# Kernel tuning notes

Hardware: AMD Instinct MI355X
Metric: run time of the kernel (lower is better)

## Reference

```python
"""Hybrid bidirectional encoder trunk: DEPTH interleaved pre-RMSNorm residual layers.
Layer i uses token mixer (i mod 3) alone:
  A = dense bidirectional grouped-query attention with per-head RMS-normalised q/k and
      2-D axial rotary positions (row = t // GRID_W, column = t % GRID_W), swept in 128-query blocks;
  B = LongNet-style mixture of centred dilated sliding windows (head groups with (window, dilation)
      = (128,1), (512,4), (2048,16)), keys gathered by stride, ALiBi distance penalty, group outputs
      weighted by their softmax denominators;
  C = +-128 windowed grouped-query attention with ALiBi and a learned per-head sink logit, banded blocks.
Every layer is followed by a squared-ReLU MLP (hidden 4*D_MODEL). One final RMSNorm.
Input x: (BATCH, SEQ, D_MODEL) float32. Output: (BATCH, SEQ, D_MODEL).
"""
import jax
import jax.numpy as jnp
from jax import lax

D_MODEL = 1024
BATCH = 8
SEQ = 4096
DEPTH = 4

N_MIXERS = 3
HEAD_DIM = 64
BLOCK_Q = 128
GRID_W = 64
RMS_EPS = 1e-6
D_FF = 4 * D_MODEL
A_HEADS = D_MODEL // HEAD_DIM
A_KV_HEADS = A_HEADS // 4
ROPE_THETA = 10000.0
B_GROUPS = ((128, 1), (512, 4), (2048, 16))
B_HEADS_PER_GROUP = 6
B_KV_PER_GROUP = 2
C_HEADS = D_MODEL // HEAD_DIM
C_KV_HEADS = C_HEADS // 4
C_WINDOW = 128


def rmsnorm(x, gain):
    xf = x.astype(jnp.float32)
    y = xf * lax.rsqrt(jnp.mean(xf * xf, axis=-1, keepdims=True) + RMS_EPS)
    return (y * gain.astype(jnp.float32)).astype(x.dtype)


def alibi_slopes(n_heads):
    return 2.0 ** (-8.0 * jnp.arange(1, n_heads + 1, dtype=jnp.float32) / n_heads)


def stack_blocks(y, batch, seq):
    y = jnp.moveaxis(y, 0, 1)
    return y.reshape((batch, seq) + y.shape[3:])


def axial_rope_angles(seq):
    rows = seq // GRID_W
    row = jnp.repeat(jnp.arange(rows, dtype=jnp.float32), GRID_W)
    col = jnp.tile(jnp.arange(GRID_W, dtype=jnp.float32), rows)
    axis_dim = HEAD_DIM // 2
    inv_freq = ROPE_THETA ** (-jnp.arange(0, axis_dim, 2, dtype=jnp.float32) / axis_dim)
    return row[:, None] * inv_freq, col[:, None] * inv_freq


def rotate(x, ang):
    shape = (ang.shape[0],) + (1,) * (x.ndim - 3) + (ang.shape[1],)
    cos = jnp.cos(ang).reshape(shape).astype(x.dtype)
    sin = jnp.sin(ang).reshape(shape).astype(x.dtype)
    x1, x2 = jnp.split(x, 2, axis=-1)
    return jnp.concatenate([x1 * cos - x2 * sin, x2 * cos + x1 * sin], axis=-1)


def axial_rope(x, ang_row, ang_col):
    half = HEAD_DIM // 2
    return jnp.concatenate([rotate(x[..., :half], ang_row), rotate(x[..., half:], ang_col)], axis=-1)


def mixer_a(h, w_qkv, q_gain, k_gain, w_o):
    b, s, _ = h.shape
    rep = A_HEADS // A_KV_HEADS
    qkv = h @ w_qkv
    q, k, v = jnp.split(qkv, [A_HEADS * HEAD_DIM, (A_HEADS + A_KV_HEADS) * HEAD_DIM], axis=-1)
    q = rmsnorm(q.reshape(b, s, A_KV_HEADS, rep, HEAD_DIM), q_gain)
    k = rmsnorm(k.reshape(b, s, A_KV_HEADS, HEAD_DIM), k_gain)
    v = v.reshape(b, s, A_KV_HEADS, HEAD_DIM)
    ang_row, ang_col = axial_rope_angles(s)
    q = axial_rope(q, ang_row, ang_col) * (HEAD_DIM ** -0.5)
    k = axial_rope(k, ang_row, ang_col)

    def block(i):
        qb = lax.dynamic_slice_in_dim(q, i * BLOCK_Q, BLOCK_Q, axis=1)
        sc = jnp.einsum('bqhgd,bkhd->bhgqk', qb, k).astype(jnp.float32)
        p = jax.nn.softmax(sc, axis=-1).astype(v.dtype)
        o = jnp.einsum('bhgqk,bkhd->bqhgd', p, v)
        return o.reshape(b, BLOCK_Q, A_HEADS * HEAD_DIM)

    o = stack_blocks(lax.map(block, jnp.arange(s // BLOCK_Q)), b, s)
    return o @ w_o


def mixer_b(h, w_qkv, w_o):
    b, s, _ = h.shape
    n_g = len(B_GROUPS)
    rep = B_HEADS_PER_GROUP // B_KV_PER_GROUP
    nq = n_g * B_HEADS_PER_GROUP * HEAD_DIM
    nk = n_g * B_KV_PER_GROUP * HEAD_DIM
    qkv = h @ w_qkv
    q, k, v = jnp.split(qkv, [nq, nq + nk], axis=-1)
    q = q.reshape(b, s, n_g, B_KV_PER_GROUP, rep, HEAD_DIM) * (HEAD_DIM ** -0.5)
    k = k.reshape(b, s, n_g, B_KV_PER_GROUP, HEAD_DIM)
    v = v.reshape(b, s, n_g, B_KV_PER_GROUP, HEAD_DIM)
    slopes = alibi_slopes(n_g * B_HEADS_PER_GROUP).reshape(n_g, B_KV_PER_GROUP, rep)
    outs, lses = [], []
    for g, (window, dil) in enumerate(B_GROUPS):
        n_side = (window // 2) // dil
        offs = jnp.arange(-n_side, n_side + 1) * dil
        bias = -slopes[g][:, :, None, None] * jnp.abs(offs).astype(jnp.float32)
        qg, kg, vg = q[:, :, g], k[:, :, g], v[:, :, g]

        def block(i, qg=qg, kg=kg, vg=vg, offs=offs, bias=bias):
            start = i * BLOCK_Q
            idx = start + jnp.arange(BLOCK_Q)[:, None] + offs[None, :]
            valid = (idx >= 0) & (idx < s)
            idx = jnp.clip(idx, 0, s - 1)
            kb = jnp.take(kg, idx, axis=1)
            vb = jnp.take(vg, idx, axis=1)
            qb = lax.dynamic_slice_in_dim(qg, start, BLOCK_Q, axis=1)
            sc = jnp.einsum('bqhgd,bqnhd->bhgqn', qb, kb).astype(jnp.float32) + bias
            sc = jnp.where(valid, sc, -jnp.inf)
            m = jnp.max(sc, axis=-1, keepdims=True)
            p = jnp.exp(sc - m)
            den = jnp.sum(p, axis=-1, keepdims=True)
            o = jnp.einsum('bhgqn,bqnhd->bqhgd', (p / den).astype(vb.dtype), vb)
            lse = (m + jnp.log(den))[..., 0].transpose(0, 3, 1, 2)
            return o, lse

        o_g, lse_g = lax.map(block, jnp.arange(s // BLOCK_Q))
        outs.append(stack_blocks(o_g, b, s))
        lses.append(stack_blocks(lse_g, b, s))
    alpha = jax.nn.softmax(jnp.stack(lses, axis=2), axis=2)
    o = jnp.stack(outs, axis=2) * alpha[..., None].astype(h.dtype)
    return o.reshape(b, s, nq) @ w_o


def mixer_c(h, w_qkv, sinks, w_o):
    b, s, _ = h.shape
    rep = C_HEADS // C_KV_HEADS
    span = BLOCK_Q + 2 * C_WINDOW
    qkv = h @ w_qkv
    q, k, v = jnp.split(qkv, [C_HEADS * HEAD_DIM, (C_HEADS + C_KV_HEADS) * HEAD_DIM], axis=-1)
    q = q.reshape(b, s, C_KV_HEADS, rep, HEAD_DIM) * (HEAD_DIM ** -0.5)
    pad = ((0, 0), (C_WINDOW, C_WINDOW), (0, 0), (0, 0))
    kp = jnp.pad(k.reshape(b, s, C_KV_HEADS, HEAD_DIM), pad)
    vp = jnp.pad(v.reshape(b, s, C_KV_HEADS, HEAD_DIM), pad)
    slopes = alibi_slopes(C_HEADS).reshape(C_KV_HEADS, rep)[:, :, None, None]
    sink = sinks.astype(jnp.float32).reshape(1, C_KV_HEADS, rep, 1, 1)

    def block(i):
        start = i * BLOCK_Q
        qb = lax.dynamic_slice_in_dim(q, start, BLOCK_Q, axis=1)
        kb = lax.dynamic_slice_in_dim(kp, start, span, axis=1)
        vb = lax.dynamic_slice_in_dim(vp, start, span, axis=1)
        tq = start + jnp.arange(BLOCK_Q)
        tk = start - C_WINDOW + jnp.arange(span)
        dist = jnp.abs(tk[None, :] - tq[:, None])
        valid = (dist <= C_WINDOW) & (tk[None, :] >= 0) & (tk[None, :] < s)
        sc = jnp.einsum('bqhgd,bkhd->bhgqk', qb, kb).astype(jnp.float32)
        sc = jnp.where(valid, sc - slopes * dist.astype(jnp.float32), -jnp.inf)
        logits = jnp.concatenate([sc, jnp.broadcast_to(sink, sc.shape[:-1] + (1,))], axis=-1)
        p = jax.nn.softmax(logits, axis=-1)[..., :-1].astype(vb.dtype)
        o = jnp.einsum('bhgqk,bkhd->bqhgd', p, vb)
        return o.reshape(b, BLOCK_Q, C_HEADS * HEAD_DIM)

    o = stack_blocks(lax.map(block, jnp.arange(s // BLOCK_Q)), b, s)
    return o @ w_o


def squared_relu_mlp(h, w1, w2):
    u = jax.nn.relu(h @ w1)
    return (u * u) @ w2


def setup_inputs(seed: int = 0) -> dict:
    key = jax.random.key(seed)
    ks = iter(jax.random.split(key, 32))
    kinds = [i % N_MIXERS for i in range(DEPTH)]
    n_a, n_b, n_c = kinds.count(0), kinds.count(1), kinds.count(2)

    def dense(k, shape):
        return jax.random.normal(k, shape, jnp.float32) * (shape[-2] ** -0.5)

    def gain(k, shape):
        return 1.0 + 0.05 * jax.random.normal(k, shape, jnp.float32)

    a_cols = (A_HEADS + 2 * A_KV_HEADS) * HEAD_DIM
    b_q = len(B_GROUPS) * B_HEADS_PER_GROUP * HEAD_DIM
    b_cols = b_q + 2 * len(B_GROUPS) * B_KV_PER_GROUP * HEAD_DIM
    c_cols = (C_HEADS + 2 * C_KV_HEADS) * HEAD_DIM
    return {
        "x": jax.random.normal(next(ks), (BATCH, SEQ, D_MODEL), jnp.float32),
        "attn_norm": gain(next(ks), (DEPTH, D_MODEL)),
        "mlp_norm": gain(next(ks), (DEPTH, D_MODEL)),
        "a_w_qkv": dense(next(ks), (n_a, D_MODEL, a_cols)),
        "a_q_gain": gain(next(ks), (n_a, HEAD_DIM)),
        "a_k_gain": gain(next(ks), (n_a, HEAD_DIM)),
        "a_w_o": dense(next(ks), (n_a, A_HEADS * HEAD_DIM, D_MODEL)),
        "b_w_qkv": dense(next(ks), (n_b, D_MODEL, b_cols)),
        "b_w_o": dense(next(ks), (n_b, b_q, D_MODEL)),
        "c_w_qkv": dense(next(ks), (n_c, D_MODEL, c_cols)),
        "c_sinks": 0.5 * jax.random.normal(next(ks), (n_c, C_HEADS), jnp.float32),
        "c_w_o": dense(next(ks), (n_c, C_HEADS * HEAD_DIM, D_MODEL)),
        "mlp_w1": dense(next(ks), (DEPTH, D_MODEL, D_FF)),
        "mlp_w2": dense(next(ks), (DEPTH, D_FF, D_MODEL)),
        "final_norm": gain(next(ks), (D_MODEL,)),
    }


def reference(x, attn_norm, mlp_norm, a_w_qkv, a_q_gain, a_k_gain, a_w_o, b_w_qkv, b_w_o,
              c_w_qkv, c_sinks, c_w_o, mlp_w1, mlp_w2, final_norm):
    h = x
    used = [0, 0, 0]
    for layer in range(DEPTH):
        kind = layer % N_MIXERS
        j = used[kind]
        used[kind] += 1
        hn = rmsnorm(h, attn_norm[layer])
        if kind == 0:
            mix = mixer_a(hn, a_w_qkv[j], a_q_gain[j], a_k_gain[j], a_w_o[j])
        elif kind == 1:
            mix = mixer_b(hn, b_w_qkv[j], b_w_o[j])
        else:
            mix = mixer_c(hn, c_w_qkv[j], c_sinks[j], c_w_o[j])
        h = h + mix
        h = h + squared_relu_mlp(rmsnorm(h, mlp_norm[layer]), mlp_w1[layer], mlp_w2[layer])
    return rmsnorm(h, final_norm)
```

## Files before the change

### kernel.hip

```cpp
#include <hip/hip_runtime.h>
#include <hip/hip_cooperative_groups.h>
#include <cstdio>
#include <cstdint>
namespace cg = cooperative_groups;

namespace pg8 {
#define PG8_LAS __attribute__((address_space(3)))
typedef unsigned short bf16_t;
typedef short bf16x8 __attribute__((ext_vector_type(8)));
typedef float f32x4 __attribute__((ext_vector_type(4)));
typedef unsigned u32x4 __attribute__((ext_vector_type(4)));
constexpr int BM = 256, BK = 64, HALF = 128, HTB = HALF * BK * 2  , STAGE_BYTES = 8 * HTB, NXCD = 8, WGM = 8;

__host__ __device__ __forceinline__ int lds_byte(int r, int c) { const int st = (r >> 4) * 2 + (c >> 5), rr = r & 15, cc = c & 31, ob = rr * 64 + cc * 2; return st * 1024 + (ob ^ (((ob >> 9) & 1) << 5)); }
__host__ __device__ __forceinline__ void stage_rc(int b, int& R, int& C) { const int st = b / 1024, sb = b % 1024, swz = sb ^ (((sb >> 9) & 1) << 5); R = (st >> 1) * 16 + swz / 64; C = (st & 1) * 32 + (swz % 64) / 2; }
__host__ __device__ __forceinline__ int perm32(int rho) { const int n = rho >> 4, i = rho & 15; return 8 * (i >> 2) + 4 * n + (i & 3); }

struct Unit { int pm, pn; };
struct Gemm { const bf16_t* A; const bf16_t* Bt; int M, N, K; };

struct StaticOrder {
    int nM, nN, nwg, G, c;
    __host__ __device__ void init(int M, int N, int G_, int c_) { nM = M / BM; nN = N / BM; nwg = nM * nN; G = G_; c = c_; }
    __host__ __device__ bool next(int i, Unit& u) const {
// ... 296 lines not shown
        }
        if constexpr (ALIGN_EPI) { if (wr == 0) PG8_BAR; }
        if constexpr (!Epi::AFTER_DRAIN) { E(acc, cur, wr, wc, fr, fq); S.done(cur); }
        if (!has_next) break;
#pragma unroll
        for (int a = 0; a < 2; ++a)
#pragma unroll
            for (int b = 0; b < 2; ++b)
#pragma unroll
                for (int m = 0; m < 4; ++m)
#pragma unroll
                    for (int n = 0; n < 2; ++n) acc[a][b][m][n] = (f32x4){0.f, 0.f, 0.f, 0.f};
        cur = nxt; cA = nA; cB = nB; ++ui;
        if constexpr (ALIGN_EPI) { if (wr == 1) PG8_BAR; }
    }
    PG8_WAIT_V(0);
    if constexpr (!ALIGN_EPI) { if (wr == 0) PG8_BAR; }
    PG8_BAR;
    if constexpr (Epi::AFTER_DRAIN) { E.fused(acc, cur, wr, wc, fr, fq, lds, wid, lane); S.done(cur); }
#undef PG8_SA
#undef PG8_SB
#undef PG8_STAGE
#undef PG8_LDA
#undef PG8_LDB
#undef PG8_MMA
#undef PG8_WAIT_V
#undef PG8_WAIT_L
#undef PG8_BAR
#undef PG8_SCHED
}
}
using namespace pg8;
using pg8::bf16_t; using pg8::bf16x8; using pg8::f32x4; using pg8::u32x4; using pg8::cvt_pk_bf16;
#define LAS __attribute__((address_space(3)))
typedef float f32x16 __attribute__((ext_vector_type(16)));
typedef unsigned u32x2 __attribute__((ext_vector_type(2)));
#define LDS_WAIT() asm volatile("s_waitcnt lgkmcnt(0)" ::: "memory")
typedef float f32x2_t __attribute__((ext_vector_type(2)));
typedef __bf16 bf16x2_t __attribute__((ext_vector_type(2)));
__device__ __forceinline__ unsigned cvtpk_s(float lo, float hi) { f32x2_t v = {lo, hi}; bf16x2_t b = __builtin_convertvector(v, bf16x2_t); return __builtin_bit_cast(unsigned, b); }

constexpr size_t WE_QKV0 = 0, WE_QKV1 = WE_QKV0 + 1536 * 1024, WE_QKV2 = WE_QKV1 + 2048 * 1024, WE_QKV3 = WE_QKV2 + 1536 * 1024;
constexpr size_t WE_WO0 = WE_QKV3 + 1536 * 1024, WE_WO1 = WE_WO0 + 1024 * 1024, WE_WO2 = WE_WO1 + 1024 * 1152, WE_WO3 = WE_WO2 + 1024 * 1024;
constexpr size_t WE_W1 = WE_WO3 + 1024 * 1024, WE_W2 = WE_W1 + 4 * (size_t)4096 * 1024, WE_END = WE_W2 + 4 * (size_t)4096 * 1024;
static_assert(WS_W + WE_END * 2 <= WS_HB, "weights fit");

struct Params { const float* in[15]; float* out; unsigned char* ws; };

__device__ __forceinline__ float wave_sum(float v) {
#pragma unroll
    for (int o = 1; o < 64; o <<= 1) v += __shfl_xor(v, o);
    return v;
}

__device__ __forceinline__ void tr_item(const float* __restrict__ W, int K, int N, int Npad, bf16_t* WT, const float* __restrict__ gain, int mode, int nheads, int nperm, LAS float* scr, int item, int lane) {
    const int nblk = Npad >> 5, kb = item / nblk, nb = item - kb * nblk, k0 = 64 * kb, R0 = 32 * nb;
    int src0 = R0; bool valid = true, perm = false;
    if (mode == 1) { const int pn = R0 >> 8, c = R0 & 255, bj = c >> 7, wc = (c >> 5) & 3, hcol = 4 * pn + wc; valid = hcol < nheads; perm = hcol < nperm; src0 = hcol * 64 + 32 * bj; }
#pragma unroll 8
    for (int i = 0; i < 32; ++i) {
        const int kk = 2 * i + (lane >> 5);
        float w = 0.f;
        if (valid) { w = W[(size_t)(k0 + kk) * N + src0 + (lane & 31)]; if (gain) w *= gain[k0 + kk]; }
        scr[kk * 33 + (lane & 31)] = w;
    }
    LDS_WAIT();
    const int c8 = lane & 7;
#pragma unroll
    for (int jj = 0; jj < 4; ++jj) {
        const int e = (lane >> 3) + 8 * jj;
        const int se = perm ? (16 * ((e >> 2) & 1) + 4 * (e >> 3) + (e & 3)) : e;
        const LAS float* s = scr + (8 * c8) * 33 + se;
        u32x4 o; o.x = cvt_pk_bf16(s[0 * 33], s[1 * 33]); o.y = cvt_pk_bf16(s[2 * 33], s[3 * 33]); o.z = cvt_pk_bf16(s[4 * 33], s[5 * 33]); o.w = cvt_pk_bf16(s[6 * 33], s[7 * 33]);
        *(u32x4*)(WT + (size_t)(R0 + e) * K + k0 + 8 * c8) = o;
    }
    LDS_WAIT();
}

__device__ __forceinline__ void prologue(const Params& p, LAS unsigned char* lds, int gw, int NGW, int wave, int lane) {
    float* ss = (float*)(p.ws + WS_SSP);
    bf16_t* WB = (bf16_t*)(p.ws + WS_W);
    LAS float* scr = (LAS float*)(lds + wave * 16384);
    const float* attn_norm = p.in[1]; const float* mlp_norm = p.in[2];
    constexpr int I_QA = 16 * (1536 / 32), I_QB = 16 * (2048 / 32), I_WO = 16 * 32, I_WOB = 18 * 32, I_W1 = 16 * 128, I_W2 = 64 * 32;
    constexpr int NITEMS = 3 * I_QA + I_QB + 3 * I_WO + I_WOB + 4 * I_W1 + 4 * I_W2;
    for (int it = gw; it < NITEMS; it += NGW) {
        int r = it;
        if (r < I_QA) { tr_item(p.in[3], 1024, 1536, 1536, WB + WE_QKV0, attn_norm + 0 * DM, 1, 24, 20, scr, r, lane); continue; } r -= I_QA;
        if (r < I_QB) { tr_item(p.in[7], 1024, 1920, 2048, WB + WE_QKV1, attn_norm + 1 * DM, 1, 30, 0, scr, r, lane); continue; } r -= I_QB;
        if (r < I_QA) { tr_item(p.in[9], 1024, 1536, 1536, WB + WE_QKV2, attn_norm + 2 * DM, 1, 24, 0, scr, r, lane); continue; } r -= I_QA;
        if (r < I_QA) { tr_item(p.in[3] + (size_t)1024 * 1536, 1024, 1536, 1536, WB + WE_QKV3, attn_norm + 3 * DM, 1, 24, 20, scr, r, lane); continue; } r -= I_QA;
        if (r < I_WO) { tr_item(p.in[6], 1024, 1024, 1024, WB + WE_WO0, nullptr, 0, 0, 0, scr, r, lane); continue; } r -= I_WO;
        if (r < I_WOB) { tr_item(p.in[8], 1152, 1024, 1024, WB + WE_WO1, nullptr, 0, 0, 0, scr, r, lane); continue; } r -= I_WOB;
        if (r < I_WO) { tr_item(p.in[11], 1024, 1024, 1024, WB + WE_WO2, nullptr, 0, 0, 0, scr, r, lane); continue; } r -= I_WO;
        if (r < I_WO) { tr_item(p.in[6] + (size_t)1024 * 1024, 1024, 1024, 1024, WB + WE_WO3, nullptr, 0, 0, 0, scr, r, lane); continue; } r -= I_WO;
        if (r < 4 * I_W1) { const int l = r / I_W1; tr_item(p.in[12] + (size_t)l * 1024 * 4096, 1024, 4096, 4096, WB + WE_W1 + (size_t)l * 4096 * 1024, mlp_norm + l * DM, 0, 0, 0, scr, r - l * I_W1, lane); continue; } r -= 4 * I_W1;
        { const int l = r / I_W2; tr_item(p.in[13] + (size_t)l * 4096 * 1024, 4096, 1024, 1024, WB + WE_W2 + (size_t)l * 4096 * 1024, nullptr, 0, 0, 0, scr, r - l * I_W2, lane); }
    }
    const float* x = p.in[0]; bf16_t* hb = (bf16_t*)(p.ws + WS_HB);
    for (int m = gw; m < MTOK; m += NGW) {
        const f32x4* xr = (const f32x4*)(x + (size_t)m * DM) + lane;
        f32x4 v[4]; float s = 0.f;
#pragma unroll
        for (int j = 0; j < 4; ++j) { v[j] = xr[64 * j]; s += (v[j].x * v[j].x + v[j].y * v[j].y) + (v[j].z * v[j].z + v[j].w * v[j].w); }
        s = wave_sum(s);
        u32x2* o8 = (u32x2*)(hb + (size_t)m * DM) + lane;
#pragma unroll
        for (int j = 0; j < 4; ++j) { u32x2 w; w.x = cvt_pk_bf16(v[j].x, v[j].y); w.y = cvt_pk_bf16(v[j].z, v[j].w); o8[64 * j] = w; }
        if (lane < 16) ss[(size_t)m * 16 + lane] = (lane == 0) ? s : 0.f;
    }
}

constexpr int AT_ROWB = 144, AT_TILEB = 64 * AT_ROWB, AT_BUFB = 2 * AT_TILEB;
template <int MODE> __device__ __forceinline__ void attn_phase(LAS unsigned char* lds, const bf16_t* __restrict__ Qg, const bf16_t* __restrict__ Kg, const bf16_t* __restrict__ Vg, bf16_t* Og, float* LSE, const float* __restrict__ sinks) {
    int tid_ = threadIdx.x; asm volatile("" : "+v"(tid_));
    const int tid = tid_, lane = tid & 63, wave = __builtin_amdgcn_readfirstlane(tid >> 6), r32 = lane & 31, hi = lane >> 5;
    constexpr int NQ = (MODE == 0) ? 2 : 1;
    constexpr int QU = 256 * NQ;
    constexpr int NUNITS = (MODE == 1) ? 3 * 768 : 2048 / NQ;
    constexpr int HQ = (MODE == 1) ? 6 : 16, HKV = (MODE == 1) ? 2 : 4, WIN = (MODE == 1) ? 64 : 128, OPITCH = (MODE == 1) ? 1152 : 1024;
    const int srow = tid >> 3, schunk = tid & 7;
    const unsigned sdst = (unsigned)(srow * AT_ROWB + schunk * 16);
    for (int un = blockIdx.x; un < NUNITS; un += gridDim.x) {
        int g = 0, vb, hq, qb;
        if (MODE == 1) { g = un / 768; const int r = un - g * 768; const int nqbs = 4 - 2 * g;   qb = r & ((1 << nqbs) - 1); const int r2 = r >> nqbs; hq = r2 % 6; vb = r2 / 6; }
        else if (MODE == 0) { qb = un & 7; hq = (un >> 3) & 15; vb = un >> 7; }
        else { qb = un & 15; hq = (un >> 4) & 15; vb = un >> 8; }
        const int gsh = 2 * g, lsh = 12 - gsh, L = 1 << lsh;
        const int kvh = (MODE == 1) ? hq / 3 : hq >> 2;
        const int q0 = qb * QU, qw = q0 + 32 * NQ * wave;
        const size_t gq = (MODE == 1) ? (size_t)g * ((size_t)NBATCH * 6 * SEQ * 64) : 0, gk = (MODE == 1) ? (size_t)g * ((size_t)NBATCH * 2 * SEQ * 64) : 0;
        bf16x8 qf[NQ][4];
#pragma unroll
        for (int j = 0; j < NQ; ++j) {
            const bf16_t* qp = Qg + gq + ((((size_t)(vb * HQ + hq)) << lsh) + qw + 32 * j + r32) * 64 + 8 * hi;
#pragma unroll
            for (int s = 0; s < 4; ++s) qf[j][s] = *(const bf16x8*)(qp + 16 * s);
        }
        const bf16_t* kbase = Kg + gk + (((size_t)(vb * HKV + kvh)) << lsh) * 64;
        const bf16_t* vbase = Vg + gk + ((((size_t)(vb * HKV + kvh)) * 64) << lsh);
        int lo = 0, hiT = L >> 6;
        if (MODE != 0) { lo = (q0 - WIN) >> 6; if (lo < 0) lo = 0; int h2 = ((q0 + 255 + WIN) >> 6) + 1; if (h2 < hiT) hiT = h2; }
        float slope2 = 0.f;
        if (MODE == 1) slope2 = exp2f(-8.0f * (float)(g * 6 + hq + 1) / 18.0f) * (float)(1 << gsh) * LOG2E;
        if (MODE == 2) slope2 = exp2f(-8.0f * (float)(hq + 1) / 16.0f) * LOG2E;
        float mrun[NQ], lrun[NQ];
        f32x16 oacc[NQ][2];
#pragma unroll
        for (int j = 0; j < NQ; ++j) {
            mrun[j] = NEG_BIG; lrun[j] = 0.f;
            if (MODE == 2) { mrun[j] = sinks[hq] * LOG2E; lrun[j] = (hi == 0) ? 1.f : 0.f; }
#pragma unroll
            for (int i = 0; i < 16; ++i) { oacc[j][0][i] = 0.f; oacc[j][1][i] = 0.f; }
        }
        u32x4 kreg, vreg;
        kreg = *(const u32x4*)(kbase + (size_t)lo * 4096 + tid * 8);
        vreg = *(const u32x4*)(vbase + ((size_t)srow << lsh) + lo * 64 + schunk * 8);
        *(LAS u32x4*)(lds + sdst) = kreg; *(LAS u32x4*)(lds + AT_TILEB + sdst) = vreg;
        __syncthreads();
        for (int kt = lo; kt < hiT; ++kt) {
            const int buf = (kt - lo) & 1;
            const bool more = (kt + 1 < hiT);
            if (more) {
                kreg = *(const u32x4*)(kbase + (size_t)(kt + 1) * 4096 + tid * 8);
                vreg = *(const u32x4*)(vbase + ((size_t)srow << lsh) + (kt + 1) * 64 + schunk * 8);
            }
            bool active = true;
            if (MODE != 0) active = !((64 * kt + 63 < qw - WIN) || (64 * kt > qw + 31 + WIN));
            if (active) {
                const LAS unsigned char* kl = lds + buf * AT_BUFB;
                const LAS unsigned char* vl = kl + AT_TILEB;
                f32x16 sacc[NQ][2];
#pragma unroll
                for (int kb = 0; kb < 2; ++kb) {
#pragma unroll
                    for (int j = 0; j < NQ; ++j)
#pragma unroll
                        for (int i = 0; i < 16; ++i) sacc[j][kb][i] = 0.f;
#pragma unroll
                    for (int s = 0; s < 4; ++s) {
                        const bf16x8 kf = *(const LAS bf16x8*)(kl + (32 * kb + r32) * AT_ROWB + (2 * s + hi) * 16);
#pragma unroll
                        for (int j = 0; j < NQ; ++j) sacc[j][kb] = __builtin_amdgcn_mfma_f32_32x32x16_bf16(kf, qf[j][s], sacc[j][kb], 0, 0, 0);
                    }
                }
                bf16x8 pf[NQ][2][2];
#pragma unroll
                for (int j = 0; j < NQ; ++j) {
                    if (MODE != 0) {
                        const float fd0 = (float)(64 * kt + 4 * hi - (qw + r32));
#pragma unroll
                        for (int kb = 0; kb < 2; ++kb)
#pragma unroll
                            for (int i = 0; i < 16; ++i) {
                                const float dist = fabsf(fd0 + (float)(32 * kb + 8 * (i >> 2) + (i & 3)));
                                sacc[j][kb][i] = (dist <= (float)WIN) ? (sacc[j][kb][i] - slope2 * dist) : NEG_BIG;
                            }
                    }
                    float mx = sacc[j][0][0];
#pragma unroll
                    for (int i = 1; i < 16; ++i) mx = fmaxf(mx, sacc[j][0][i]);
#pragma unroll
                    for (int i = 0; i < 16; ++i) mx = fmaxf(mx, sacc[j][1][i]);
                    mx = fmaxf(mx, __shfl_xor(mx, 32));
                    if (__builtin_amdgcn_ballot_w64(mx > mrun[j]) != 0ull) {
                        const float mnew = fmaxf(mrun[j], mx);
                        const float alpha = __builtin_amdgcn_exp2f(mrun[j] - mnew);
                        mrun[j] = mnew;
                        lrun[j] *= alpha;
#pragma unroll
                        for (int i = 0; i < 16; ++i) { oacc[j][0][i] *= alpha; oacc[j][1][i] *= alpha; }
                    }
                    const float mcur = mrun[j];
                    float ps = 0.f;
#pragma unroll
                    for (int kb = 0; kb < 2; ++kb)
#pragma unroll
                        for (int i = 0; i < 16; ++i) { const float pv = __builtin_amdgcn_exp2f(sacc[j][kb][i] - mcur); sacc[j][kb][i] = pv; ps += pv; }
                    lrun[j] += ps;
#pragma unroll
                    for (int kb = 0; kb < 2; ++kb)
#pragma unroll
                        for (int hh = 0; hh < 2; ++hh) {
                            u32x4 w; w.x = cvtpk_s(sacc[j][kb][8 * hh + 0], sacc[j][kb][8 * hh + 1]); w.y = cvtpk_s(sacc[j][kb][8 * hh + 2], sacc[j][kb][8 * hh + 3]);
                            w.z = cvtpk_s(sacc[j][kb][8 * hh + 4], sacc[j][kb][8 * hh + 5]); w.w = cvtpk_s(sacc[j][kb][8 * hh + 6], sacc[j][kb][8 * hh + 7]);
                            pf[j][kb][hh] = __builtin_bit_cast(bf16x8, w);
                        }
                }
#pragma unroll
                for (int db = 0; db < 2; ++db)
#pragma unroll
                    for (int kb = 0; kb < 2; ++kb)
#pragma unroll
                        for (int hh = 0; hh < 2; ++hh) {
                            const bf16x8 vf = *(const LAS bf16x8*)(vl + (32 * db + r32) * AT_ROWB + (2 * (2 * kb + hh) + hi) * 16);
#pragma unroll
                            for (int j = 0; j < NQ; ++j) oacc[j][db] = __builtin_amdgcn_mfma_f32_32x32x16_bf16(vf, pf[j][kb][hh], oacc[j][db], 0, 0, 0);
                        }
            }
            if (more) {
                LAS unsigned char* nb = lds + (buf ^ 1) * AT_BUFB;
                *(LAS u32x4*)(nb + sdst) = kreg; *(LAS u32x4*)(nb + AT_TILEB + sdst) = vreg;
            }
            __syncthreads();
        }
#pragma unroll
        for (int j = 0; j < NQ; ++j) {
            const float ltot = lrun[j] + __shfl_xor(lrun[j], 32);
            const float inv = 1.0f / ltot;
            int row, hglob;
            if (MODE == 1) { const int dmask = (1 << gsh) - 1; const int b = vb >> gsh, rr = vb & dmask; row = b * SEQ + rr + ((qw + r32) << gsh); hglob = g * 6 + hq; }
            else { row = vb * SEQ + qw + 32 * j + r32; hglob = hq; }
            bf16_t* op = Og + (size_t)row * OPITCH + hglob * 64 + 4 * hi;
#pragma unroll
            for (int db = 0; db < 2; ++db)
#pragma unroll
                for (int q4 = 0; q4 < 4; ++q4) {
                    u32x2 w; w.x = cvtpk_s(oacc[j][db][4 * q4 + 0] * inv, oacc[j][db][4 * q4 + 1] * inv); w.y = cvtpk_s(oacc[j][db][4 * q4 + 2] * inv, oacc[j][db][4 * q4 + 3] * inv);
                    *(u32x2*)(op + 32 * db + 8 * q4) = w;
                }
            if (MODE == 1) { if (hi == 0) LSE[(size_t)row * 18 + hglob] = mrun[j] + __builtin_amdgcn_logf(ltot); }
        }
    }
}

__device__ __forceinline__ void attn_dense_fast(LAS unsigned char* lds, const bf16_t* __restrict__ Qg, const bf16_t* __restrict__ Kg, const bf16_t* __restrict__ Vg, bf16_t* Og) {
    int tid_ = threadIdx.x; asm volatile("" : "+v"(tid_));
    const int tid = tid_, lane = tid & 63, wave = __builtin_amdgcn_readfirstlane(tid >> 6), r32 = lane & 31, hi = lane >> 5;
    constexpr int NQ = 2, NUNITS = 1024, NT = SEQ / 64;
    constexpr int VRING = 2 * AT_TILEB;
    const int srow = tid >> 3, schunk = tid & 7;
    const unsigned sdst = (unsigned)(srow * AT_ROWB + schunk * 16);
    { unsigned z = 0u; asm volatile("" : "+v"(z));
      for (int i = tid; i < 3 * AT_TILEB / 16; i += 512) *(LAS u32x4*)(lds + VRING + i * 16) = (u32x4){z, z, z, z}; }
    __syncthreads();
    for (int un = blockIdx.x; un < NUNITS; un += gridDim.x) {
        const int qb = un & 7, hq = (un >> 3) & 15, vb = un >> 7, kvh = hq >> 2;
        const int qw = qb * 512 + 64 * wave;
        bf16x8 qf[NQ][4];
#pragma unroll
        for (int j = 0; j < NQ; ++j) {
            const bf16_t* qp = Qg + ((size_t)(vb * 16 + hq) * SEQ + qw + 32 * j + r32) * 64 + 8 * hi;
#pragma unroll
            for (int s = 0; s < 4; ++s) qf[j][s] = *(const bf16x8*)(qp + 16 * s);
        }
        const char* kbu = (const char*)(Kg + (size_t)(vb * 4 + kvh) * SEQ * 64);
        const char* vbu = (const char*)(Vg + (size_t)(vb * 4 + kvh) * 64 * SEQ);
        const unsigned kof = (unsigned)tid * 16u, vof = (unsigned)(srow * SEQ + schunk * 8) * 2u;
        float lsum[NQ]; f32x16 oacc[NQ][2]; bf16x8 pfp[NQ][2][2];
#pragma unroll
        for (int j = 0; j < NQ; ++j) {
            lsum[j] = 0.f;
#pragma unroll
            for (int i = 0; i < 16; ++i) { oacc[j][0][i] = 0.f; oacc[j][1][i] = 0.f; }
#pragma unroll
            for (int kb = 0; kb < 2; ++kb)
#pragma unroll
                for (int hh = 0; hh < 2; ++hh) pfp[j][kb][hh] = (bf16x8){0, 0, 0, 0, 0, 0, 0, 0};
        }
        u32x4 kreg = *(const u32x4*)(kbu + kof), vreg = *(const u32x4*)(vbu + vof);
        *(LAS u32x4*)(lds + sdst) = kreg; *(LAS u32x4*)(lds + VRING + sdst) = vreg;
        __syncthreads();
        int vprev = VRING + 2 * AT_TILEB, vcur = VRING, vnext = VRING + AT_TILEB;
#pragma unroll 1
        for (int kt = 0; kt < NT; ++kt) {
            const int tn = (kt + 1 < NT) ? kt + 1 : kt;
            kreg = *(const u32x4*)(kbu + (size_t)tn * 8192 + kof);
            vreg = *(const u32x4*)(vbu + (size_t)tn * 128 + vof);
            const LAS unsigned char* kl = lds + (kt & 1) * AT_TILEB;
            const LAS unsigned char* vl = lds + vprev;
#pragma unroll
            for (int kb = 0; kb < 2; ++kb) {
                f32x16 sacc[NQ];
#pragma unroll
                for (int j = 0; j < NQ; ++j)
#pragma unroll
                    for (int i = 0; i < 16; ++i) sacc[j][i] = 0.f;
#pragma unroll
                for (int s = 0; s < 4; ++s) {
                    const bf16x8 kf = *(const LAS bf16x8*)(kl + (32 * kb + r32) * AT_ROWB + (2 * s + hi) * 16);
#pragma unroll
                    for (int j = 0; j < NQ; ++j) sacc[j] = __builtin_amdgcn_mfma_f32_32x32x16_bf16(kf, qf[j][s], sacc[j], 0, 0, 0);
                }
#pragma unroll
                for (int hh = 0; hh < 2; ++hh)
#pragma unroll
                    for (int db = 0; db < 2; ++db) {
                        const bf16x8 vf = *(const LAS bf16x8*)(vl + (32 * db + r32) * AT_ROWB + (2 * (2 * kb + hh) + hi) * 16);
#pragma unroll
                        for (int j = 0; j < NQ; ++j) oacc[j][db] = __builtin_amdgcn_mfma_f32_32x32x16_bf16(vf, pfp[j][kb][hh], oacc[j][db], 0, 0, 0);
                    }
#pragma unroll
                for (int j = 0; j < NQ; ++j) {
                    float ps = 0.f;
#pragma unroll
                    for (int i = 0; i < 16; ++i) { const float pv = __builtin_amdgcn_exp2f(sacc[j][i]); sacc[j][i] = pv; ps += pv; }
                    lsum[j] += ps;
#pragma unroll
                    for (int hh = 0; hh < 2; ++hh) {
                        u32x4 w; w.x = cvtpk_s(sacc[j][8 * hh + 0], sacc[j][8 * hh + 1]); w.y = cvtpk_s(sacc[j][8 * hh + 2], sacc[j][8 * hh + 3]);
                        w.z = cvtpk_s(sacc[j][8 * hh + 4], sacc[j][8 * hh + 5]); w.w = cvtpk_s(sacc[j][8 * hh + 6], sacc[j][8 * hh + 7]);
                        pfp[j][kb][hh] = __builtin_bit_cast(bf16x8, w);
                    }
                }
            }
            *(LAS u32x4*)(lds + ((kt + 1) & 1) * AT_TILEB + sdst) = kreg; *(LAS u32x4*)(lds + vnext + sdst) = vreg;
            { const int tmp = vprev; vprev = vcur; vcur = vnext; vnext = tmp; }
            __syncthreads();
        }
        {
            const LAS unsigned char* vl = lds + vprev;
#pragma unroll
            for (int db = 0; db < 2; ++db)
#pragma unroll
                for (int kb = 0; kb < 2; ++kb)
#pragma unroll
                    for (int hh = 0; hh < 2; ++hh) {
                        const bf16x8 vf = *(const LAS bf16x8*)(vl + (32 * db + r32) * AT_ROWB + (2 * (2 * kb + hh) + hi) * 16);
#pragma unroll
                        for (int j = 0; j < NQ; ++j) oacc[j][db] = __builtin_amdgcn_mfma_f32_32x32x16_bf16(vf, pfp[j][kb][hh], oacc[j][db], 0, 0, 0);
                    }
        }
        __syncthreads();
#pragma unroll
        for (int j = 0; j < NQ; ++j) {
            const float ltot = lsum[j] + __shfl_xor(lsum[j], 32);
            const float inv = 1.0f / ltot;
            const int row = vb * SEQ + qw + 32 * j + r32;
            bf16_t* op = Og + (size_t)row * 1024 + hq * 64 + 4 * hi;
#pragma unroll
            for (int db = 0; db < 2; ++db)
#pragma unroll
                for (int q4 = 0; q4 < 4; ++q4) {
                    u32x2 w; w.x = cvtpk_s(oacc[j][db][4 * q4 + 0] * inv, oacc[j][db][4 * q4 + 1] * inv); w.y = cvtpk_s(oacc[j][db][4 * q4 + 2] * inv, oacc[j][db][4 * q4 + 3] * inv);
                    *(u32x2*)(op + 32 * db + 8 * q4) = w;
                }
        }
    }
}

__device__ __forceinline__ void mixb_fix(bf16_t* Og, const float* LSE, int gw, int NGW, int lane) {
    asm volatile("" : "+v"(lane));
    for (int m = gw; m < MTOK; m += NGW) {
        const float* ls = LSE + (size_t)m * 18;
#pragma unroll
        for (int c3 = 0; c3 < 3; ++c3) {
            const int c = lane + 64 * c3;
            if (c < 144) {
                const int head = c >> 3, g = head / 6, kr = head - 6 * g;
                const float l0 = ls[kr], l1 = ls[6 + kr], l2 = ls[12 + kr];
                const float mx = fmaxf(l0, fmaxf(l1, l2));
                const float e0 = exp2f(l0 - mx), e1 = exp2f(l1 - mx), e2 = exp2f(l2 - mx);
                const float a = ((g == 0) ? e0 : (g == 1) ? e1 : e2) / (e0 + e1 + e2);
                u32x4* pp = (u32x4*)(Og + (size_t)m * 1152) + c;
                u32x4 w = *pp;
                unsigned ww[4] = {w.x, w.y, w.z, w.w};
#pragma unroll
                for (int k = 0; k < 4; ++k) { const float f0 = __builtin_bit_cast(float, ww[k] << 16) * a, f1 = __builtin_bit_cast(float, ww[k] & 0xffff0000u) * a; ww[k] = cvt_pk_bf16(f0, f1); }
                w.x = ww[0]; w.y = ww[1]; w.z = ww[2]; w.w = ww[3];
                *pp = w;
            }
        }
    }
}

#define XB_TMO      128
#define XB_XCNT(j)  (256  + 64 * (j))
#define XB_XSUB(j)  (1280 + 64 * (j))
#define XB_XGEN(j)  (2304 + 64 * (j))
#define XB_TOP      3328
#define XB_TOPGEN   3392
#define XCD_BAR_WORDS 3456
#define XB_SPIN_CAP (1u << 18)

__device__ __forceinline__ unsigned xb_ld(unsigned* p)              { return __hip_atomic_load(p, __ATOMIC_RELAXED, __HIP_MEMORY_SCOPE_AGENT); }
__device__ __forceinline__ unsigned xb_add(unsigned* p, unsigned v) { return __hip_atomic_fetch_add(p, v, __ATOMIC_RELAXED, __HIP_MEMORY_SCOPE_AGENT); }
__device__ __forceinline__ unsigned xb_xcc_id() { return (unsigned)__builtin_amdgcn_s_getreg((3 << 11) | 20) & 0xFu; }
#define XB_SPIN(cond, bar) do { unsigned _sp = 0; while (cond) { __builtin_amdgcn_s_sleep(1); \
    if ((++_sp & 255u) == 0u) { if (xb_ld(&(bar)[XB_TMO])) break; if (_sp > XB_SPIN_CAP) { atomicAdd(&(bar)[XB_TMO], 1u); break; } } } } while (0)

struct XcdBarrier {
    unsigned* bar; unsigned x;
    volatile LAS unsigned* st;
};

__device__ __forceinline__ XcdBarrier xcd_barrier_post(unsigned* bar, volatile LAS unsigned* st) {
    XcdBarrier b; b.bar = bar; b.x = xb_xcc_id(); b.st = st;
    if (threadIdx.x == 0) (void)xb_add(&bar[XB_XCNT(b.x)], 1u);
    return b;
}
__device__ __forceinline__ void xcd_barrier_complete(unsigned* bar, unsigned x, unsigned& nloc, unsigned& nx) {
    const unsigned G = gridDim.x * gridDim.y * gridDim.z;
    unsigned sum, cnt, mine, sp = 0u;
    for (;;) {
        sum = 0u; cnt = 0u; mine = 0u;
#pragma unroll
        for (unsigned j = 0; j < 16; ++j) { const unsigned c = xb_ld(&bar[XB_XCNT(j)]); sum += c; cnt += (c > 0u) ? 1u : 0u; mine = (j == x) ? c : mine; }
        if (sum == G) break;
        __builtin_amdgcn_s_sleep(1);
        if ((++sp & 255u) == 0u) { if (xb_ld(&bar[XB_TMO])) break; if (sp > XB_SPIN_CAP) { atomicAdd(&bar[XB_TMO], 1u); break; } }
    }
    nloc = mine > 0u ? mine : 1u; nx = cnt > 0u ? cnt : 1u;
}

__device__ __forceinline__ void xcd_barrier(const XcdBarrier& b) {
    asm volatile("s_waitcnt vmcnt(0)" ::: "memory");
    __syncthreads();
    if (threadIdx.x == 0) {
        unsigned* bar = b.bar;
        __builtin_amdgcn_s_waitcnt(0);
        unsigned nloc = b.st[0], nx = b.st[1];
        if (nloc == 0u) { xcd_barrier_complete(bar, b.x, nloc, nx); b.st[0] = nloc; b.st[1] = nx; }
        const unsigned old = xb_add(&bar[XB_XSUB(b.x)], 1u);
        const unsigned gen = old / nloc;
        if (old + 1u == (gen + 1u) * nloc) {
            __builtin_amdgcn_fence(__ATOMIC_RELEASE, "agent");
            asm volatile("s_waitcnt vmcnt(0)" ::: "memory");
            const unsigned og = xb_add(&bar[XB_TOP], 1u);
            const unsigned tg = og / nx;
            if (og + 1u == (tg + 1u) * nx) xb_add(&bar[XB_TOPGEN], 1u);
            else XB_SPIN(xb_ld(&bar[XB_TOPGEN]) == tg, bar);
            __builtin_amdgcn_fence(__ATOMIC_ACQUIRE, "agent");
            xb_add(&bar[XB_XGEN(b.x)], 1u);
            asm volatile("s_waitcnt vmcnt(0)" ::: "memory");
        } else {
            XB_SPIN(xb_ld(&bar[XB_XGEN(b.x)]) == gen, bar);
            __builtin_amdgcn_fence(__ATOMIC_ACQUIRE, "agent");
            asm volatile("s_waitcnt vmcnt(0)" ::: "memory");
        }
    }
    __syncthreads();
}

__device__ __forceinline__ void fill_rstd(LAS unsigned char* lds, const pg8::StaticOrder& S, const float* ssp) {
    LAS float* rs = (LAS float*)(lds + LDS_RSTD);
    int tid = threadIdx.x; asm volatile("" : "+v"(tid));
    for (int i0 = 0; i0 < 8; i0 += 2) {
        pg8::Unit u; const int i = i0 + (tid >> 8);
        if (S.next(i, u)) rs[i * 256 + (tid & 255)] = __builtin_amdgcn_rsqf(row_ss(ssp, u.pm * 256 + (tid & 255)) * (1.0f / DM) + RMS_EPS);
    }
    __syncthreads();
}

__global__ void __launch_bounds__(512, 2) fwd_kernel(Params p) {
    extern __shared__ __attribute__((aligned(16))) unsigned char lds_raw[];
    LAS unsigned char* lds = (LAS unsigned char*)lds_raw;
    cg::grid_group grid = cg::this_grid();
    volatile LAS unsigned* xst = (volatile LAS unsigned*)(lds + LDS_BYTES - 64);
    if (threadIdx.x < 2) xst[threadIdx.x] = 0u;
    __syncthreads();
    XcdBarrier xbar = xcd_barrier_post((unsigned*)(p.ws + WS_BAR), xst);
    {
        LAS float* rope = (LAS float*)(lds + LDS_ROPE); LAS float* gl = (LAS float*)(lds + LDS_GAIN);
        for (int i = threadIdx.x; i < 1024; i += 512) { const int pos = i >> 4, f = i & 15; const float ang = (float)pos * exp2f(-(float)f * 0.83048202372184059f); rope[2 * i] = cosf(ang); rope[2 * i + 1] = sinf(ang); }
        if (threadIdx.x < 256) { const int i = threadIdx.x, ja = i >> 7, qk = (i >> 6) & 1, d = i & 63; gl[i] = (qk == 0 ? p.in[4] : p.in[5])[ja * 64 + d]; }
    }
#define GRID_SYNC() do { asm volatile("s_waitcnt vmcnt(0) lgkmcnt(0)" ::: "memory"); grid.sync(); asm volatile("buffer_inv sc1\n\ts_waitcnt vmcnt(0)" ::: "memory"); GRID_SYNC2(); } while (0)
#define XBAR_SYNC() do { xcd_barrier(xbar); asm volatile("buffer_inv sc1\n\ts_waitcnt vmcnt(0)" ::: "memory"); } while (0)
#ifdef PROBE_DUP_SYNC
#define GRID_SYNC2() do { grid.sync(); asm volatile("buffer_inv sc1\n\ts_waitcnt vmcnt(0)" ::: "memory"); } while (0)
#else
#define GRID_SYNC2() do { } while (0)
#endif
    const int wave = __builtin_amdgcn_readfirstlane((int)threadIdx.x >> 6);
#define LANE() ({ int l_ = (int)threadIdx.x & 63; asm volatile("" : "+v"(l_)); l_; })
    const int G = gridDim.x, gw = blockIdx.x * 8 + wave, NGW = G * 8;
    unsigned char* ws = p.ws;
#define WSP() ({ unsigned char* q_ = ws; asm volatile("" : "+s"(q_)); q_; })
#define SSP(i) ((float*)(WSP() + WS_SSP) + (size_t)(i) * MTOK * 16)
#define LSE_ ((float*)(WSP() + WS_LSE))
#define WB_ ((bf16_t*)(WSP() + WS_W))
#define HB_ ((bf16_t*)(WSP() + WS_HB))
#define U_ ((bf16_t*)(WSP() + WS_U))
#define Qb_ ((bf16_t*)(WSP() + WS_Q))
#define Kb_ ((bf16_t*)(WSP() + WS_K))
#define Vb_ ((bf16_t*)(WSP() + WS_VT))
#define Ob_ ((bf16_t*)(WSP() + WS_O))
    float* h = p.out;

#ifndef PHMASK
#define PHMASK 0xffff
#endif
    if (PHMASK & 1) prologue(p, lds, gw, NGW, wave, LANE());
#ifdef PROBE_DUP_PRO
    __syncthreads(); prologue(p, lds, gw, NGW, wave, LANE());
#endif
    GRID_SYNC();

#pragma unroll 1
    for (int layer = 0; layer < 4; ++layer) {
        const int kind = (layer == 3) ? 0 : layer;
        const int ja = (layer == 3) ? 1 : 0;
        const size_t weq = (layer == 0) ? WE_QKV0 : (layer == 1) ? WE_QKV1 : (layer == 2) ? WE_QKV2 : WE_QKV3;
        const size_t weo = (layer == 0) ? WE_WO0 : (layer == 1) ? WE_WO1 : (layer == 2) ? WE_WO2 : WE_WO3;
        if (kind == 0 && (PHMASK & 2)) {
            pg8::Gemm g{HB_, WB_ + weq, MTOK, 1536, DM}; pg8::StaticOrder S; S.init(MTOK, 1536, G, (int)blockIdx.x);
            fill_rstd(lds, S, SSP(2 * layer));
            pg8::EpiQKV<0> E{WSP(), lds, ja, 0};
            pg8::gemm_phase<pg8::EpiQKV<0>, pg8::StaticOrder, true, true>(lds, g, S, E);
        } else if (kind == 1 && (PHMASK & 4)) {
            pg8::Gemm g{HB_, WB_ + weq, MTOK, 2048, DM}; pg8::StaticOrder S; S.init(MTOK, 2048, G, (int)blockIdx.x);
            fill_rstd(lds, S, SSP(2 * layer));
            pg8::EpiQKV<1> E{WSP(), lds, 0, 0};
            pg8::gemm_phase<pg8::EpiQKV<1>, pg8::StaticOrder, true, true>(lds, g, S, E);
        } else if (kind == 2 && (PHMASK & 8)) {
            pg8::Gemm g{HB_, WB_ + weq, MTOK, 1536, DM}; pg8::StaticOrder S; S.init(MTOK, 1536, G, (int)blockIdx.x);
            fill_rstd(lds, S, SSP(2 * layer));
            pg8::EpiQKV<2> E{WSP(), lds, 0, 0};
            pg8::gemm_phase<pg8::EpiQKV<2>, pg8::StaticOrder, true, true>(lds, g, S, E);
        }
        XBAR_SYNC();
        if (kind == 0) {
            const LAS float* gl = (const LAS float*)(lds + LDS_GAIN) + ja * 128;
            int lane3 = threadIdx.x & 63; asm volatile("" : "+v"(lane3));
            float gq = fabsf(gl[lane3]), gk = fabsf(gl[64 + lane3]);
#pragma unroll
            for (int o = 1; o < 64; o <<= 1) { gq = fmaxf(gq, __shfl_xor(gq, o)); gk = fmaxf(gk, __shfl_xor(gk, o)); }
            const bool fastp = __builtin_amdgcn_readfirstlane((QSCALE * 64.0f * gq * gk <= 60.0f) ? 1 : 0) != 0;
            if (fastp) { if (PHMASK & 16) attn_dense_fast(lds, Qb_, Kb_, Vb_, Ob_); }
            else if (PHMASK & 16) attn_phase<0>(lds, Qb_, Kb_, Vb_, Ob_, LSE_, nullptr);
#ifdef PROBE_DUP_A
            __syncthreads(); attn_phase<0>(lds, Qb_, Kb_, Vb_, Ob_, LSE_, nullptr);
#endif
        }
        else if (kind == 1) { if (PHMASK & 32) attn_phase<1>(lds, Qb_, Kb_, Vb_, Ob_, LSE_, nullptr);
#ifdef PROBE_DUP_BC
            __syncthreads(); attn_phase<1>(lds, Qb_, Kb_, Vb_, Ob_, LSE_, nullptr);
#endif
            XBAR_SYNC(); mixb_fix(Ob_, LSE_, gw, NGW, LANE()); }
        else { if (PHMASK & 64) attn_phase<2>(lds, Qb_, Kb_, Vb_, Ob_, LSE_, p.in[10]);
#ifdef PROBE_DUP_BC
            __syncthreads(); attn_phase<2>(lds, Qb_, Kb_, Vb_, Ob_, LSE_, p.in[10]);
#endif
        }
        XBAR_SYNC();
        if (PHMASK & 128) {
            const int Ko = (kind == 1) ? 1152 : 1024;
            pg8::Gemm g{Ob_, WB_ + weo, MTOK, DM, Ko}; pg8::StaticOrder S; S.init(MTOK, DM, G, (int)blockIdx.x);
            pg8::EpiRes E{(layer == 0) ? p.in[0] : (const float*)h, h, HB_, SSP(2 * layer + 1)};
            pg8::gemm_phase<pg8::EpiRes, pg8::StaticOrder, true, true>(lds, g, S, E);
        }
        XBAR_SYNC();
        if (PHMASK & 256) {
            pg8::Gemm g{HB_, WB_ + WE_W1 + (size_t)layer * 4096 * 1024, MTOK, DFF, DM}; pg8::StaticOrder S; S.init(MTOK, DFF, G, (int)blockIdx.x);
            fill_rstd(lds, S, SSP(2 * layer + 1));
            pg8::EpiMlp1 E{lds, U_, 0};
            pg8::gemm_phase<pg8::EpiMlp1, pg8::StaticOrder, true, true>(lds, g, S, E);
#ifdef PROBE_DUP_MLP1
            __syncthreads(); pg8::gemm_phase<pg8::EpiMlp1, pg8::StaticOrder, true, true>(lds, g, S, E);
#endif
        }
        XBAR_SYNC();
        if (PHMASK & 512) {
            pg8::Gemm g{U_, WB_ + WE_W2 + (size_t)layer * 4096 * 1024, MTOK, DM, DFF}; pg8::StaticOrder S; S.init(MTOK, DM, G, (int)blockIdx.x);
            pg8::EpiRes E{h, h, HB_, SSP(2 * layer + 2)};
            pg8::gemm_phase<pg8::EpiRes, pg8::StaticOrder, true, true>(lds, g, S, E);
        }
        XBAR_SYNC();
    }
    {
        const float* fg = p.in[14]; const float* ss8 = SSP(8);
        const int lane2 = LANE();
        for (int m = gw; m < MTOK; m += NGW) {
            const float rstd = __builtin_amdgcn_rsqf(row_ss(ss8, m) * (1.0f / DM) + RMS_EPS);
            f32x4* hr = (f32x4*)(h + (size_t)m * DM) + lane2;
#pragma unroll
            for (int j = 0; j < 4; ++j) { const f32x4 gg = ((const f32x4*)fg)[64 * j + lane2]; f32x4 v = hr[64 * j]; v = v * rstd * gg; hr[64 * j] = v; }
        }
    }
}

extern "C" void kernel_launch(void* const* d_in, const int* in_sizes, int n_in, void* d_out, int out_size, void* d_ws, size_t ws_size, hipStream_t stream) {
    static int grid = 0;
    if (grid == 0) {
        if (n_in != 15 || out_size != MTOK * DM || ws_size < WS_END) { fprintf(stderr, "kernel_launch: unexpected shapes (n_in %d out %d ws %zu)\n", n_in, out_size, ws_size); grid = -1; return; }
        int dev = 0, cus = 0, per_cu = 0;
        hipGetDevice(&dev);
        hipDeviceGetAttribute(&cus, hipDeviceAttributeMultiprocessorCount, dev);
        if (hipFuncSetAttribute((const void*)fwd_kernel, hipFuncAttributeMaxDynamicSharedMemorySize, LDS_BYTES) != hipSuccess) { fprintf(stderr, "kernel_launch: hipFuncSetAttribute failed\n"); grid = -1; return; }
        if (hipOccupancyMaxActiveBlocksPerMultiprocessor(&per_cu, (const void*)fwd_kernel, 512, LDS_BYTES) != hipSuccess || per_cu < 1) { fprintf(stderr, "kernel_launch: occupancy query gave %d\n", per_cu); per_cu = 1; }
        (void)hipGetLastError();
        grid = cus * per_cu;
    }
    if (grid < 0) return;
    if (hipMemsetAsync((char*)d_ws + WS_BAR, 0, 16384, stream) != hipSuccess) { fprintf(stderr, "kernel_launch: hipMemsetAsync failed\n"); return; }
    Params p{};
    for (int i = 0; i < 15; ++i) p.in[i] = (const float*)d_in[i];
    p.out = (float*)d_out; p.ws = (unsigned char*)d_ws;
    void* args[] = {&p};
    hipError_t e = hipLaunchCooperativeKernel((const void*)fwd_kernel, dim3(grid), dim3(512), args, LDS_BYTES, stream);
    if (e != hipSuccess) fprintf(stderr, "cooperative launch failed: %s (grid %d)\n", hipGetErrorString(e), grid);
}
```

Before: 5.233 ms.

## Software-pipeline attention QK/softmax across key halves with MFMA/exp interleaving

Restructures the inner attention loop so the exp/pack of the previous key half's scores overlaps the QK^T MFMAs of the next half, with sB carried across iterations and drained after the loop. It adds sched_group_barrier hints to interleave MFMA, VALU and LDS reads. It also casts the workspace pointer through the global address space so the compiler can emit global instead of flat accesses. The change costs more live registers (two score accumulators), which may lower occupancy or cause spills, and the initial NEG_BIG scores rely on exp2 giving zero so the first PV adds nothing.

```diff
diff --git a/kernel.hip b/kernel.hip
--- a/kernel.hip
+++ b/kernel.hip
@@ -622,6 +622,11 @@
         *(LAS u32x4*)(lds + sdst) = kreg; *(LAS u32x4*)(lds + VRING + sdst) = vreg;
         __syncthreads();
         int vprev = VRING + 2 * AT_TILEB, vcur = VRING, vnext = VRING + AT_TILEB;
+        f32x16 sB[NQ];
+#pragma unroll
+        for (int j = 0; j < NQ; ++j)
+#pragma unroll
+            for (int i = 0; i < 16; ++i) sB[j][i] = NEG_BIG;
 #pragma unroll 1
         for (int kt = 0; kt < NT; ++kt) {
             const int tn = (kt + 1 < NT) ? kt + 1 : kt;
@@ -629,57 +634,32 @@
             vreg = *(const u32x4*)(vbu + (size_t)tn * 128 + vof);
             const LAS unsigned char* kl = lds + (kt & 1) * AT_TILEB;
             const LAS unsigned char* vl = lds + vprev;
-#pragma unroll
-            for (int kb = 0; kb < 2; ++kb) {
-                f32x16 sacc[NQ];
-#pragma unroll
-                for (int j = 0; j < NQ; ++j)
-#pragma unroll
-                    for (int i = 0; i < 16; ++i) sacc[j][i] = 0.f;
-#pragma unroll
-                for (int s = 0; s < 4; ++s) {
-                    const bf16x8 kf = *(const LAS bf16x8*)(kl + (32 * kb + r32) * AT_ROWB + (2 * s + hi) * 16);
-#pragma unroll
-                    for (int j = 0; j < NQ; ++j) sacc[j] = __builtin_amdgcn_mfma_f32_32x32x16_bf16(kf, qf[j][s], sacc[j], 0, 0, 0);
-                }
-#pragma unroll
-                for (int hh = 0; hh < 2; ++hh)
-#pragma unroll
-                    for (int db = 0; db < 2; ++db) {
-                        const bf16x8 vf = *(const LAS bf16x8*)(vl + (32 * db + r32) * AT_ROWB + (2 * (2 * kb + hh) + hi) * 16);
-#pragma unroll
-                        for (int j = 0; j < NQ; ++j) oacc[j][db] = __builtin_amdgcn_mfma_f32_32x32x16_bf16(vf, pfp[j][kb][hh], oacc[j][db], 0, 0, 0);
-                    }
-#pragma unroll
-                for (int j = 0; j < NQ; ++j) {
-                    float ps = 0.f;
-#pragma unroll
-                    for (int i = 0; i < 16; ++i) { const float pv = __builtin_amdgcn_exp2f(sacc[j][i]); sacc[j][i] = pv; ps += pv; }
-                    lsum[j] += ps;
-#pragma unroll
-                    for (int hh = 0; hh < 2; ++hh) {
-                        u32x4 w; w.x = cvtpk_s(sacc[j][8 * hh + 0], sacc[j][8 * hh + 1]); w.y = cvtpk_s(sacc[j][8 * hh + 2], sacc[j][8 * hh + 3]);
-                        w.z = cvtpk_s(sacc[j][8 * hh + 4], sacc[j][8 * hh + 5]); w.w = cvtpk_s(sacc[j][8 * hh + 6], sacc[j][8 * hh + 7]);
-                        pfp[j][kb][hh] = __builtin_bit_cast(bf16x8, w);
-                    }
-                }
-            }
+#define AF_QK(dst, kb) do { _Pragma("unroll") for (int j = 0; j < NQ; ++j) _Pragma("unroll") for (int i = 0; i < 16; ++i) dst[j][i] = 0.f; \
+            _Pragma("unroll") for (int s = 0; s < 4; ++s) { const bf16x8 kf = *(const LAS bf16x8*)(kl + (32 * (kb) + r32) * AT_ROWB + (2 * s + hi) * 16); \
+                _Pragma("unroll") for (int j = 0; j < NQ; ++j) dst[j] = __builtin_amdgcn_mfma_f32_32x32x16_bf16(kf, qf[j][s], dst[j], 0, 0, 0); } } while (0)
+#define AF_PV(kb) do { _Pragma("unroll") for (int hh = 0; hh < 2; ++hh) _Pragma("unroll") for (int db = 0; db < 2; ++db) { \
+            const bf16x8 vf = *(const LAS bf16x8*)(vl + (32 * db + r32) * AT_ROWB + (2 * (2 * (kb) + hh) + hi) * 16); \
+            _Pragma("unroll") for (int j = 0; j < NQ; ++j) oacc[j][db] = __builtin_amdgcn_mfma_f32_32x32x16_bf16(vf, pfp[j][kb][hh], oacc[j][db], 0, 0, 0); } } while (0)
+#define AF_EXP(src, kb) do { _Pragma("unroll") for (int j = 0; j < NQ; ++j) { float ps = 0.f; \
+            _Pragma("unroll") for (int i = 0; i < 16; ++i) { const float pv = __builtin_amdgcn_exp2f(src[j][i]); src[j][i] = pv; ps += pv; } \
+            lsum[j] += ps; \
+            _Pragma("unroll") for (int hh = 0; hh < 2; ++hh) { u32x4 w; w.x = cvtpk_s(src[j][8 * hh + 0], src[j][8 * hh + 1]); w.y = cvtpk_s(src[j][8 * hh + 2], src[j][8 * hh + 3]); \
+                w.z = cvtpk_s(src[j][8 * hh + 4], src[j][8 * hh + 5]); w.w = cvtpk_s(src[j][8 * hh + 6], src[j][8 * hh + 7]); pfp[j][kb][hh] = __builtin_bit_cast(bf16x8, w); } } } while (0)
+#define AF_SCHED() do { _Pragma("unroll") for (int q_ = 0; q_ < 16; ++q_) { __builtin_amdgcn_sched_group_barrier(0x008, 1, 0); __builtin_amdgcn_sched_group_barrier(0x400, 2, 0); \
+            __builtin_amdgcn_sched_group_barrier(0x002, 3, 0); __builtin_amdgcn_sched_group_barrier(0x100, 1, 0); } } while (0)
+            f32x16 sA[NQ];
+            AF_QK(sA, 0); AF_PV(0); AF_EXP(sB, 1);
+            AF_SCHED();
+            AF_QK(sB, 1); AF_PV(1); AF_EXP(sA, 0);
+            AF_SCHED();
             *(LAS u32x4*)(lds + ((kt + 1) & 1) * AT_TILEB + sdst) = kreg; *(LAS u32x4*)(lds + vnext + sdst) = vreg;
             { const int tmp = vprev; vprev = vcur; vcur = vnext; vnext = tmp; }
             __syncthreads();
         }
         {
             const LAS unsigned char* vl = lds + vprev;
-#pragma unroll
-            for (int db = 0; db < 2; ++db)
-#pragma unroll
-                for (int kb = 0; kb < 2; ++kb)
-#pragma unroll
-                    for (int hh = 0; hh < 2; ++hh) {
-                        const bf16x8 vf = *(const LAS bf16x8*)(vl + (32 * db + r32) * AT_ROWB + (2 * (2 * kb + hh) + hi) * 16);
-#pragma unroll
-                        for (int j = 0; j < NQ; ++j) oacc[j][db] = __builtin_amdgcn_mfma_f32_32x32x16_bf16(vf, pfp[j][kb][hh], oacc[j][db], 0, 0, 0);
-                    }
+            AF_EXP(sB, 1);
+            AF_PV(0); AF_PV(1);
         }
         __syncthreads();
 #pragma unroll
@@ -826,7 +806,8 @@
 #define LANE() ({ int l_ = (int)threadIdx.x & 63; asm volatile("" : "+v"(l_)); l_; })
     const int G = gridDim.x, gw = blockIdx.x * 8 + wave, NGW = G * 8;
     unsigned char* ws = p.ws;
-#define WSP() ({ unsigned char* q_ = ws; asm volatile("" : "+s"(q_)); q_; })
+#define GAS __attribute__((address_space(1)))
+#define WSP() ({ GAS unsigned char* q_ = (GAS unsigned char*)ws; asm volatile("" : "+s"(q_)); (unsigned char*)q_; })
 #define SSP(i) ((float*)(WSP() + WS_SSP) + (size_t)(i) * MTOK * 16)
 #define LSE_ ((float*)(WSP() + WS_LSE))
 #define WB_ ((bf16_t*)(WSP() + WS_W))
```

Result: no change. 5.165 ms (-1.3%).
